# Performance work log

Measured on AMD Instinct MI355X. Metric: run time of the kernel, lower is better.

Reference implementation:

```python
import math
import jax, jax.numpy as jnp
from jax import lax
import numpy as np

D_MODEL = 2048
BATCH = 8
SEQ = 2048
DEPTH = 2

HEAD_DIM = 64
GROUP_WIDTH = D_MODEL // 4
D_MIX = 4 * GROUP_WIDTH
H_A = GROUP_WIDTH // HEAD_DIM
G_A = 2
CMP_BLK = 32
CMP_STRIDE = 16
CMP_HIDDEN = 128
SLC_BLK = 64
N_SEL = 8
WIN_A = 512
H_B = GROUP_WIDTH // HEAD_DIM
G_B = 2
WIN_B = 128
CONV_CH = GROUP_WIDTH
CONV_W = 3
H_D = GROUP_WIDTH // HEAD_DIM
DILATED = ((128, 1), (512, 4), (2048, 16))
NUM_BUCKETS = 32
MAX_DISTANCE = 2048
N_BIAS_HEADS = H_A + H_B + H_D
BLOCK = 128
RMS_EPS = 1e-6
NEG = -1e30
FORCE = 1e4

SEG_SIZES = (
    H_A * HEAD_DIM,
    G_A * HEAD_DIM, G_A * HEAD_DIM,
    G_A * HEAD_DIM, G_A * HEAD_DIM,
    G_A * HEAD_DIM, G_A * HEAD_DIM,
    3 * H_A,
    GROUP_WIDTH,
    H_B * HEAD_DIM, G_B * HEAD_DIM, G_B * HEAD_DIM, GROUP_WIDTH,
    CONV_CH, CONV_CH, CONV_CH, GROUP_WIDTH,
    H_D * HEAD_DIM, H_D * HEAD_DIM, H_D * HEAD_DIM, GROUP_WIDTH,
)
D_IN = sum(SEG_SIZES)


def rms_norm(x, w):
    xf = x.astype(jnp.float32)
    y = xf * lax.rsqrt(jnp.mean(xf * xf, axis=-1, keepdims=True) + RMS_EPS)
    return (y * w.astype(jnp.float32)).astype(x.dtype)


def t5_bucket(dist):
    exact = NUM_BUCKETS // 2
    d = jnp.maximum(dist, 0)
    large = exact + (jnp.log(jnp.maximum(d, exact).astype(jnp.float32) / exact)
                     / math.log(MAX_DISTANCE / exact) * (NUM_BUCKETS - exact)).astype(jnp.int32)
    return jnp.where(d < exact, d, jnp.minimum(large, NUM_BUCKETS - 1))


def masked_softmax(s, mask):
    s = jnp.where(mask, s, NEG)
    e = jnp.where(mask, jnp.exp(s - jnp.max(s, axis=-1, keepdims=True)), 0.0)
    return e / jnp.maximum(jnp.sum(e, axis=-1, keepdims=True), 1e-30)


def to_heads(t, n):
    b, s, _ = t.shape
    return t.reshape(b, s, n, HEAD_DIM).transpose(0, 2, 1, 3)


def from_heads(t):
    b, n, s, hd = t.shape
    return t.transpose(0, 2, 1, 3).reshape(b, s, n * hd)


def banded_attention(q, k, v, max_dist, bias_tab, dist_scale=1, sink=None):
    b, h, s, hd = q.shape
    hkv = k.shape[1]
    r = h // hkv
    nprev = -(-max_dist // BLOCK)
    nb = -(-s // BLOCK)
    sp = nb * BLOCK
    pad = sp - s
    qp = jnp.pad(q, ((0, 0), (0, 0), (0, pad), (0, 0)))
    kp = jnp.pad(k, ((0, 0), (0, 0), (nprev * BLOCK, pad), (0, 0))).reshape(b, hkv, nb + nprev, BLOCK, hd)
    vp = jnp.pad(v, ((0, 0), (0, 0), (nprev * BLOCK, pad), (0, 0))).reshape(b, hkv, nb + nprev, BLOCK, hd)
    kw = jnp.concatenate([kp[:, :, j:j + nb] for j in range(nprev + 1)], axis=3)
    vw = jnp.concatenate([vp[:, :, j:j + nb] for j in range(nprev + 1)], axis=3)
    wlen = (nprev + 1) * BLOCK
    qb = qp.reshape(b, hkv, r, nb, BLOCK, hd)
    sc = jnp.einsum('bgrcqd,bgckd->bgrcqk', qb, kw).astype(jnp.float32) * (hd ** -0.5)
    qi = jnp.arange(BLOCK)[:, None]
    kj = jnp.arange(wlen)[None, :]
    dist = qi - kj + nprev * BLOCK
    kpos = jnp.arange(nb)[:, None, None] * BLOCK + kj[None] - nprev * BLOCK
    mask = (dist >= 0)[None] & (dist <= max_dist)[None] & (kpos >= 0)
    bias = bias_tab[t5_bucket(dist * dist_scale)].astype(jnp.float32)
    bias = bias.transpose(2, 0, 1).reshape(hkv, r, BLOCK, wlen)[None, :, :, None]
    sc = jnp.where(mask, sc + bias, NEG)
    lse = jax.nn.logsumexp(sc, axis=-1)
    if sink is not None:
        lse = jnp.logaddexp(lse, sink.astype(jnp.float32).reshape(hkv, r)[None, :, :, None, None])
    p = jnp.exp(sc - lse[..., None])
    o = jnp.einsum('bgrcqk,bgckd->bgrcqd', p, vw).reshape(b, h, sp, hd)[:, :, :s]
    return o, lse.reshape(b, h, sp)[:, :, :s]


def nsa_mixer(q, kc, vc, ks, vs, kw, vw, gates, cmp_pos, cmp_w1, cmp_w2, bias_tab):
    b, h, s, hd = q.shape
    g = kc.shape[1]
    r = h // g
    scale = hd ** -0.5
    t_pos = jnp.arange(s)
    qg = q.reshape(b, g, r, s, hd)

    n_cmp = (s - CMP_BLK) // CMP_STRIDE + 1
    cmp_start = jnp.arange(n_cmp) * CMP_STRIDE
    tok = cmp_start[:, None] + jnp.arange(CMP_BLK)[None]

    def compress(t, pos, w1, w2):
        blocks = t[:, :, tok] + pos
        flat = blocks.reshape(b, g, n_cmp, CMP_BLK * hd)
        return jax.nn.silu(flat @ w1) @ w2

    kcmp = compress(kc, cmp_pos[0], cmp_w1[0], cmp_w2[0])
    vcmp = compress(vc, cmp_pos[1], cmp_w1[1], cmp_w2[1])
    dist_c = t_pos[:, None] - (cmp_start + CMP_BLK - 1)[None]
    bias_c = bias_tab[t5_bucket(dist_c)].astype(jnp.float32).transpose(2, 0, 1).reshape(g, r, s, n_cmp)
    sc = jnp.einsum('bgrsd,bgcd->bgrsc', qg, kcmp).astype(jnp.float32) * scale + bias_c
    p_cmp = masked_softmax(sc, dist_c >= 0)
    o_cmp = jnp.einsum('bgrsc,bgcd->bgrsd', p_cmp, vcmp).reshape(b, h, s, hd)

    n_slc = s // SLC_BLK
    n_sel = min(N_SEL, n_slc)
    slc_start = jnp.arange(n_slc) * SLC_BLK
    overlap = ((cmp_start[:, None] < slc_start[None] + SLC_BLK)
               & (cmp_start[:, None] + CMP_BLK > slc_start[None])).astype(jnp.float32)
    imp = jnp.einsum('bgrsc,cn->bgsn', p_cmp, overlap)
    cur = (t_pos // SLC_BLK)[:, None]
    blk = jnp.arange(n_slc)[None]
    forced = (blk == 0) | (blk == cur) | (blk == cur - 1)
    imp = jnp.where(blk > cur, NEG, jnp.where(forced, FORCE, imp))
    _, sel = lax.top_k(imp, n_sel)
    ksb = ks.reshape(b, g, n_slc, SLC_BLK, hd)
    vsb = vs.reshape(b, g, n_slc, SLC_BLK, hd)
    tab_g = bias_tab.reshape(NUM_BUCKETS, g, r).transpose(1, 0, 2)
    gather = jax.vmap(jax.vmap(lambda blocks, ids: blocks[ids]))
    n_tok = n_sel * SLC_BLK

    def sel_chunk(args):
        qc, idc, tq = args
        nq = tq.shape[0]
        kg = gather(ksb, idc).reshape(b, g, nq, n_tok, hd)
        vg = gather(vsb, idc).reshape(b, g, nq, n_tok, hd)
        kpos = (idc[..., None] * SLC_BLK + jnp.arange(SLC_BLK)).reshape(b, g, nq, n_tok)
        dist = tq[:, None] - kpos
        bias = jax.vmap(lambda tb, bk: tb[bk], in_axes=(0, 1), out_axes=1)(tab_g, t5_bucket(dist))
        bias = jnp.moveaxis(bias, -1, 2).astype(jnp.float32)
        sc_s = jnp.einsum('bgrqd,bgqtd->bgrqt', qc, kg).astype(jnp.float32) * scale + bias
        p = masked_softmax(sc_s, (dist >= 0)[:, :, None])
        return jnp.einsum('bgrqt,bgqtd->bgrqd', p, vg)

    nchunk = s // BLOCK
    q_ch = jnp.moveaxis(qg.reshape(b, g, r, nchunk, BLOCK, hd), 3, 0)
    id_ch = jnp.moveaxis(sel.reshape(b, g, nchunk, BLOCK, n_sel), 2, 0)
    t_ch = t_pos.reshape(nchunk, BLOCK)
    o_slc = lax.map(sel_chunk, (q_ch, id_ch, t_ch))
    o_slc = jnp.moveaxis(o_slc, 0, 3).reshape(b, h, s, hd)

    o_win, _ = banded_attention(q, kw, vw, WIN_A - 1, bias_tab)

    gt = jax.nn.sigmoid(gates.astype(jnp.float32)).reshape(b, s, 3, h).transpose(2, 0, 3, 1)[..., None]
    return gt[0] * o_cmp + gt[1] * o_slc + gt[2] * o_win


def short_conv_mixer(bg, cg, hx, conv_w):
    u = cg * hx
    y = lax.conv_general_dilated(u, conv_w[:, None, :].astype(u.dtype), window_strides=(1,),
                                 padding=[(CONV_W - 1, 0)], dimension_numbers=('NWC', 'WIO', 'NWC'),
                                 feature_group_count=u.shape[-1])
    return bg * y


def dilated_mixer(q, k, v, bias_tab):
    b, h, s, hd = q.shape
    outs, lses = [], []
    for window, dil in DILATED:
        def split(t):
            return t.reshape(b, h, s // dil, dil, hd).transpose(0, 3, 1, 2, 4).reshape(b * dil, h, s // dil, hd)
        o, lse = banded_attention(split(q), split(k), split(v), window // dil, bias_tab, dist_scale=dil)
        outs.append(o.reshape(b, dil, h, s // dil, hd).transpose(0, 2, 3, 1, 4).reshape(b, h, s, hd))
        lses.append(lse.reshape(b, dil, h, s // dil).transpose(0, 2, 3, 1).reshape(b, h, s))
    wts = jax.nn.softmax(jnp.stack(lses), axis=0)
    return jnp.einsum('pbhs,pbhsd->bhsd', wts, jnp.stack(outs))


def hybrid_layer(x, norm_w, w_in, w_out, conv_w, sinks, cmp_pos, cmp_w1, cmp_w2, rel_bias):
    hn = rms_norm(x, norm_w)
    proj = hn @ w_in
    offs = np.cumsum(SEG_SIZES)[:-1].tolist()
    (aq, akc, avc, aks, avs, akw, avw, agates, agate,
     bq, bk, bv, bgate, cb, cc, ch, cgate, dq, dk, dv, dgate) = jnp.split(proj, offs, axis=-1)

    o_a = nsa_mixer(to_heads(aq, H_A), to_heads(akc, G_A), to_heads(avc, G_A), to_heads(aks, G_A),
                    to_heads(avs, G_A), to_heads(akw, G_A), to_heads(avw, G_A), agates,
                    cmp_pos, cmp_w1, cmp_w2, rel_bias[:, :H_A])
    o_b, _ = banded_attention(to_heads(bq, H_B), to_heads(bk, G_B), to_heads(bv, G_B), WIN_B - 1,
                              rel_bias[:, H_A:H_A + H_B], sink=sinks)
    o_c = short_conv_mixer(cb, cc, ch, conv_w)
    o_d = dilated_mixer(to_heads(dq, H_D), to_heads(dk, H_D), to_heads(dv, H_D), rel_bias[:, H_A + H_B:])

    mix = jnp.concatenate([
        from_heads(o_a).astype(x.dtype) * jax.nn.silu(agate),
        from_heads(o_b).astype(x.dtype) * jax.nn.silu(bgate),
        o_c.astype(x.dtype) * jax.nn.silu(cgate),
        from_heads(o_d).astype(x.dtype) * jax.nn.silu(dgate),
    ], axis=-1)
    return x + (mix @ w_out).astype(x.dtype)


def setup_inputs(seed: int = 0) -> dict:
    key = jax.random.key(seed)
    ks = jax.random.split(key, 12)
    f32 = jnp.float32
    x = jax.random.normal(ks[0], (BATCH, SEQ, D_MODEL), f32)
    norm_w = 1.0 + 0.02 * jax.random.normal(ks[1], (DEPTH, D_MODEL), f32)
    w_in = jax.random.normal(ks[2], (DEPTH, D_MODEL, D_IN), f32) * D_MODEL ** -0.5
    w_out = jax.random.normal(ks[3], (DEPTH, D_MIX, D_MODEL), f32) * D_MIX ** -0.5
    conv_w = jax.random.normal(ks[4], (DEPTH, CONV_W, CONV_CH), f32) * CONV_W ** -0.5
    sinks = 0.5 * jax.random.normal(ks[5], (DEPTH, H_B), f32)
    cmp_pos = 0.1 * jax.random.normal(ks[6], (DEPTH, 2, CMP_BLK, HEAD_DIM), f32)
    cmp_w1 = jax.random.normal(ks[7], (DEPTH, 2, CMP_BLK * HEAD_DIM, CMP_HIDDEN), f32) * (CMP_BLK * HEAD_DIM) ** -0.5
    cmp_w2 = jax.random.normal(ks[8], (DEPTH, 2, CMP_HIDDEN, HEAD_DIM), f32) * CMP_HIDDEN ** -0.5
    rel_bias = 0.5 * jax.random.normal(ks[9], (NUM_BUCKETS, N_BIAS_HEADS), f32)
    final_norm_w = 1.0 + 0.02 * jax.random.normal(ks[10], (D_MODEL,), f32)
    return {"x": x, "norm_w": norm_w, "w_in": w_in, "w_out": w_out, "conv_w": conv_w,
            "sinks": sinks, "cmp_pos": cmp_pos, "cmp_w1": cmp_w1, "cmp_w2": cmp_w2,
            "rel_bias": rel_bias, "final_norm_w": final_norm_w}


def reference(x, norm_w, w_in, w_out, conv_w, sinks, cmp_pos, cmp_w1, cmp_w2, rel_bias, final_norm_w):
    for layer in range(DEPTH):
        x = hybrid_layer(x, norm_w[layer], w_in[layer], w_out[layer], conv_w[layer], sinks[layer],
                         cmp_pos[layer], cmp_w1[layer], cmp_w2[layer], rel_bias)
    return rms_norm(x, final_norm_w)
```

## Files before the change

### kernel.hip

```cpp
#include <hip/hip_runtime.h>
#include <cstdio>
#include <cstdint>

namespace pg8 {
#define PG8_LAS __attribute__((address_space(3)))
typedef unsigned short bf16_t;
typedef short bf16x8 __attribute__((ext_vector_type(8)));
typedef float f32x4 __attribute__((ext_vector_type(4)));
typedef unsigned u32x4 __attribute__((ext_vector_type(4)));
constexpr int BM = 256, BK = 64, HALF = 128, HTB = HALF * BK * 2  , STAGE_BYTES = 8 * HTB, NXCD = 8, WGM = 8;

__host__ __device__ __forceinline__ int lds_byte(int r, int c) { const int st = (r >> 4) * 2 + (c >> 5), rr = r & 15, cc = c & 31, ob = rr * 64 + cc * 2; return st * 1024 + (ob ^ (((ob >> 9) & 1) << 5)); }
__host__ __device__ __forceinline__ void stage_rc(int b, int& R, int& C) { const int st = b / 1024, sb = b % 1024, swz = sb ^ (((sb >> 9) & 1) << 5); R = (st >> 1) * 16 + swz / 64; C = (st & 1) * 32 + (swz % 64) / 2; }
__host__ __device__ __forceinline__ int perm32(int rho) { const int n = rho >> 4, i = rho & 15; return 8 * (i >> 2) + 4 * n + (i & 3); }

struct Unit { int pm, pn; };
struct Gemm { const bf16_t* A; const bf16_t* Bt; int M, N, K; };

struct StaticOrder {
    int nM, nN, nwg, G, c;
    __host__ __device__ void init(int M, int N, int G_, int c_) { nM = M / BM; nN = N / BM; nwg = nM * nN; G = G_; c = c_; }
    __host__ __device__ bool next(int i, Unit& u) const {
        const long L = (long)i * G + c; if (L >= nwg) return false;
        int wgid = (int)L; { const int q = nwg / NXCD, r = nwg % NXCD, xcd = wgid % NXCD, off = wgid / NXCD; wgid = (xcd < r ? xcd * (q + 1) : r * (q + 1) + (xcd - r) * q) + off; }
// ... 523 lines not shown
                float io = sc[kt][8 * gb + 3] + sc[kt][8 * gb + 4] + sc[kt][8 * gb + 5] + sc[kt][8 * gb + 6] + sc[kt][8 * gb + 7];
                ie += __shfl_xor(ie, 8); ie += __shfl_xor(ie, 16);
                io += __shfl_xor(io, 8); io += __shfl_xor(io, 16);
#pragma unroll
                for (int eo = 0; eo < 2; ++eo) {
                    const int n = 8 * kt + 2 * h + 4 * gb + eo;
                    const bool forced = n == 0 || n == cur || n == cur - 1;
                    const float v = forced ? 1e4f : (eo ? io : ie);
                    key[(kt * 2 + gb) * 2 + eo] = n > cur ? (unsigned)(31 - n) : ((((__float_as_uint(v) >> 5) + 1u) << 5) | (unsigned)(31 - n));
                }
            }
#pragma unroll 1
        for (int round = 0; round < 8; ++round) {
            unsigned lm = key[0];
#pragma unroll
            for (int i = 1; i < 16; ++i) lm = lm > key[i] ? lm : key[i];
            const unsigned pm = (unsigned)__shfl_xor((int)lm, 32);
            const unsigned best = lm > pm ? lm : pm;
            selmask |= 1u << (31 - (best & 31u));
#pragma unroll
            for (int i = 0; i < 16; ++i) key[i] = key[i] == best ? 0u : key[i];
        }
        const float g0 = sigmoidf(GT[rowq * 24 + 0 * 8 + head]);
#pragma unroll
        for (int r = 0; r < 16; ++r) { osc[r * 64 + lane] = oc[0][r] * g0; osc[(16 + r) * 64 + lane] = oc[1][r] * g0; }
    }
    const int ktd = t0 >> 5;
    const LAS float* tabp = tabh + (2047 - tc + 8 * h);
    {
        unsigned umask = selmask;
#pragma unroll
        for (int o = 1; o < 64; o <<= 1) umask |= (unsigned)__shfl_xor((int)umask, o);
        umask = __builtin_amdgcn_readfirstlane(umask);
        int c2 = lane & 31, h2 = lane >> 5; asm volatile("" : "+v"(c2), "+v"(h2));
        const bf16_t* kp = P + ((size_t)b * S + pi32(c2)) * LDP + C_AKS + g * 64 + 8 * h2;
        const bf16_t* vp = VT + (size_t)(VR_AVS + g * 64 + c2) * M + (size_t)b * S + 8 * h2;
        Soft st; soft_init(st);
        KVF cur, nxt;
        load_kv(cur, kp, LDP, vp, (size_t)32 * M, 32 * ktd);
        int kt = ktd;
        while (kt >= 0) {
            int nk = kt - 1;
            while (nk >= 0 && !((umask >> (nk >> 1)) & 1u)) --nk;
            if (nk >= 0) load_kv(nxt, kp, LDP, vp, (size_t)32 * M, 32 * nk);
            const int D0 = tc - 32 * kt - 8 * h;
            const bool rowsel = (selmask >> (kt >> 1)) & 1u;
            if (kt == ktd) tile_step<true, false, true>(st, cur, qf, tabp, 32 * kt, D0, 0, rowsel);
            else tile_step<false, false, true>(st, cur, qf, tabp, 32 * kt, D0, 0, rowsel);
            if (nk >= 0) cur = nxt;
            kt = nk;
        }
        const float l = st.l + __shfl_xor(st.l, 32);
        const float g1 = sigmoidf(GT[rowq * 24 + 1 * 8 + head]) / l;
#pragma unroll
        for (int r = 0; r < 16; ++r) { osc[r * 64 + lane] += st.o[0][r] * g1; osc[(16 + r) * 64 + lane] += st.o[1][r] * g1; }
    }
    {
        int c2 = lane & 31, h2 = lane >> 5; asm volatile("" : "+v"(c2), "+v"(h2));
        const bf16_t* kp = P + ((size_t)b * S + pi32(c2)) * LDP + C_AKW + g * 64 + 8 * h2;
        const bf16_t* vp = VT + (size_t)(VR_AVW + g * 64 + c2) * M + (size_t)b * S + 8 * h2;
        Soft st; soft_init(st);
        const int ktlo = (t0 - 511 > 0 ? t0 - 511 : 0) >> 5;
        KVF cur, nxt;
        load_kv(cur, kp, LDP, vp, (size_t)32 * M, 32 * ktd);
        for (int kt = ktd; kt >= ktlo; --kt) {
            if (kt > ktlo) load_kv(nxt, kp, LDP, vp, (size_t)32 * M, 32 * (kt - 1));
            const int D0 = tc - 32 * kt - 8 * h;
            if (kt == ktd) tile_step<true, false, false>(st, cur, qf, tabp, 32 * kt, D0, 0, true);
            else if (32 * kt < t0 + 7 - 511) tile_step<false, true, false>(st, cur, qf, tabp, 32 * kt, D0, 511, true);
            else tile_step<false, false, false>(st, cur, qf, tabp, 32 * kt, D0, 0, true);
            if (kt > ktlo) cur = nxt;
        }
        const float l = st.l + __shfl_xor(st.l, 32);
        const float g2 = sigmoidf(GT[rowq * 24 + 2 * 8 + head]) / l;
#pragma unroll
        for (int r = 0; r < 16; ++r) { st.o[0][r] = osc[r * 64 + lane] + st.o[0][r] * g2; st.o[1][r] = osc[(16 + r) * 64 + lane] + st.o[1][r] * g2; }
        int c3 = lane & 31; asm volatile("" : "+v"(c3));
        const size_t rowq3 = (size_t)b * S + t0 + (c3 & 7); const int head3 = g * 4 + (c3 >> 3);
        store_rows(st.o, 1.f, P + rowq3 * LDP + C_AGATE + head3 * 64, MIX + rowq3 * DM + head3 * 64, h2);
    }
}


typedef __attribute__((address_space(1))) unsigned gu32;
constexpr size_t WS_CTL = 0; constexpr size_t CTL_ZERO_BYTES = 64 * 1024; constexpr int CW_BAR = 1024;
constexpr int MISC_OFF = LDS_BYTES - 128;
#define XB_TMO      128
#define XB_XCNT(j)  (256  + 64 * (j))
#define XB_XSUB(j)  (1280 + 64 * (j))
#define XB_XGEN(j)  (2304 + 64 * (j))
#define XB_TOP      3328
#define XB_TOPGEN   3392
#define XCD_BAR_WORDS 3456
#define XB_SPIN_CAP (1u << 18)

__device__ __forceinline__ unsigned xb_ld(unsigned* p)              { return __hip_atomic_load(p, __ATOMIC_RELAXED, __HIP_MEMORY_SCOPE_AGENT); }
__device__ __forceinline__ unsigned xb_add(unsigned* p, unsigned v) { return __hip_atomic_fetch_add(p, v, __ATOMIC_RELAXED, __HIP_MEMORY_SCOPE_AGENT); }
__device__ __forceinline__ unsigned xb_xcc_id() { return (unsigned)__builtin_amdgcn_s_getreg((3 << 11) | 20) & 0xFu; }
#define XB_SPIN(cond, bar) do { unsigned _sp = 0; while (cond) { __builtin_amdgcn_s_sleep(1); \
    if ((++_sp & 255u) == 0u) { if (xb_ld(&(bar)[XB_TMO])) break; if (_sp > XB_SPIN_CAP) { atomicAdd(&(bar)[XB_TMO], 1u); break; } } } } while (0)

struct XcdBarrier {
    unsigned* bar; unsigned x;
    volatile LAS unsigned* st;
};

__device__ __forceinline__ XcdBarrier xcd_barrier_post(unsigned* bar, volatile LAS unsigned* st) {
    XcdBarrier b; b.bar = bar; b.x = xb_xcc_id(); b.st = st;
    if (threadIdx.x == 0) (void)xb_add(&bar[XB_XCNT(b.x)], 1u);
    return b;
}
__device__ __forceinline__ void xcd_barrier_complete(unsigned* bar, unsigned x, unsigned& nloc, unsigned& nx) {
    const unsigned G = gridDim.x * gridDim.y * gridDim.z;
    unsigned sum, cnt, mine, sp = 0u;
    for (;;) {
        sum = 0u; cnt = 0u; mine = 0u;
#pragma unroll
        for (unsigned j = 0; j < 16; ++j) { const unsigned c = xb_ld(&bar[XB_XCNT(j)]); sum += c; cnt += (c > 0u) ? 1u : 0u; mine = (j == x) ? c : mine; }
        if (sum == G) break;
        __builtin_amdgcn_s_sleep(1);
        if ((++sp & 255u) == 0u) { if (xb_ld(&bar[XB_TMO])) break; if (sp > XB_SPIN_CAP) { atomicAdd(&bar[XB_TMO], 1u); break; } }
    }
    nloc = mine > 0u ? mine : 1u; nx = cnt > 0u ? cnt : 1u;
}

__device__ __forceinline__ void xcd_barrier(const XcdBarrier& b) {
    asm volatile("s_waitcnt vmcnt(0)" ::: "memory");
    __syncthreads();
    if (threadIdx.x == 0) {
        unsigned* bar = b.bar;
        __builtin_amdgcn_s_waitcnt(0);
        unsigned nloc = b.st[0], nx = b.st[1];
        if (nloc == 0u) { xcd_barrier_complete(bar, b.x, nloc, nx); b.st[0] = nloc; b.st[1] = nx; }
        const unsigned old = xb_add(&bar[XB_XSUB(b.x)], 1u);
        const unsigned gen = old / nloc;
        if (old + 1u == (gen + 1u) * nloc) {
            __builtin_amdgcn_fence(__ATOMIC_RELEASE, "agent");
            asm volatile("s_waitcnt vmcnt(0)" ::: "memory");
            const unsigned og = xb_add(&bar[XB_TOP], 1u);
            const unsigned tg = og / nx;
            if (og + 1u == (tg + 1u) * nx) xb_add(&bar[XB_TOPGEN], 1u);
            else XB_SPIN(xb_ld(&bar[XB_TOPGEN]) == tg, bar);
            __builtin_amdgcn_fence(__ATOMIC_ACQUIRE, "agent");
            xb_add(&bar[XB_XGEN(b.x)], 1u);
            asm volatile("s_waitcnt vmcnt(0)" ::: "memory");
        } else {
            XB_SPIN(xb_ld(&bar[XB_XGEN(b.x)]) == gen, bar);
            __builtin_amdgcn_fence(__ATOMIC_ACQUIRE, "agent");
            asm volatile("s_waitcnt vmcnt(0)" ::: "memory");
        }
    }
    __syncthreads();
}


#define LAUNDER_S(x)
#define PH_COMMON \
    int tid_ = threadIdx.x; asm volatile("" : "+v"(tid_)); const int tid = tid_, lane = tid & 63, wib = __builtin_amdgcn_readfirstlane(tid >> 6); \
    const int G = gridDim.x; const int gthreads = G * NT, gtid = blockIdx.x * NT + tid; const int gwaves = G * NWAVES, gwave = blockIdx.x * NWAVES + wib; \
    unsigned char* ws = prm.ws; asm volatile("" : "+s"(ws)); (void)lane; (void)gthreads; (void)gtid; (void)gwaves; (void)gwave; (void)ws;

__device__ __forceinline__ void phase_prologue(const Params& prm, LAS unsigned char* ldsb) {
    PH_COMMON
    float* biasd = (float*)(ws + WS_BIASD); bf16_t* WG = (bf16_t*)(ws + WS_WG);
    bf16_t* WINT = (bf16_t*)(ws + WS_WIN); bf16_t* WOUTT = (bf16_t*)(ws + WS_WOUT); bf16_t* XB = (bf16_t*)(ws + WS_XB);
    for (int i = gtid; i < 24 * 2048; i += gthreads) { const int h = i >> 11, d = i & 2047; biasd[i] = prm.rel_bias[t5_bucket(d) * 24 + h]; }
    {
        float* img = (float*)(ws + WS_IMG);
        for (int i = gtid; i < 8 * 2048; i += gthreads) { const int h = i >> 11, d = 2047 - (i & 2047);
            img[i] = prm.rel_bias[t5_bucket(d) * 24 + h] * LOG2E;
            const int mult = (d <= 128 ? 1 : 0) + (((d & 3) == 0 && d <= 512) ? 1 : 0) + ((d & 15) == 0 ? 1 : 0);
            img[8 * 2048 + i] = mult == 0 ? -INFINITY : prm.rel_bias[t5_bucket(d) * 24 + 16 + h] * LOG2E + (mult == 1 ? 0.f : (mult == 2 ? 1.f : 1.5849625007211562f)); }
        for (int i = gtid; i < 8 * 256; i += gthreads) { const int h = i >> 8, d = 255 - (i & 255); img[16 * 2048 + i] = prm.rel_bias[t5_bucket(d) * 24 + 8 + h] * LOG2E; }
    }
    for (int i = gtid; i < DEPTH * 32 * 2048; i += gthreads) { const int k = i & 2047, j = (i >> 11) & 31, l = i >> 16;
        WG[i] = j < 24 ? f2bf(prm.w_in[(size_t)l * DM * DIN + (size_t)k * DIN + SRC_GATES + j] * prm.norm_w[l * DM + k]) : (bf16_t)0; }
    {
        bf16_t* W1T = (bf16_t*)(ws + WS_W1T); bf16_t* W2T = (bf16_t*)(ws + WS_W2T); float* PB = (float*)(ws + WS_PB);
        for (int i = gtid; i < 4 * 2048 * 128; i += gthreads) { const int j = i & 127, k = (i >> 7) & 2047, lw = i >> 18;
            const int kk = (lw & 1) ? ((k & 63) * 32 + (k >> 6)) : k;
            W1T[((size_t)lw * 128 + j) * 2048 + kk] = f2bf(prm.cmp_w1[((size_t)lw * 2048 + k) * 128 + j]); }
        for (int i = gtid; i < 4 * 128 * 64; i += gthreads) { const int e = i & 63, j = (i >> 6) & 127, lw = i >> 13; W2T[((size_t)lw * 64 + e) * 128 + j] = f2bf(prm.cmp_w2[((size_t)lw * 128 + j) * 64 + e]); }
        for (int o = gwave; o < 4 * 128; o += gwaves) { const int j = o & 127, lw = o >> 7; float a = 0.f;
            for (int k = lane; k < 2048; k += 64) a += prm.cmp_pos[(size_t)lw * 2048 + k] * prm.cmp_w1[((size_t)lw * 2048 + k) * 128 + j];
            a = wave_sum(a); if (lane == 0) PB[o] = a; }
    }
    {
        LAS float* scr = (LAS float*)(ldsb + wib * 16384);
        constexpr int I_IN = 32 * (NW_IN / 32), I_OUT = 32 * (DM / 32);
        for (int it = gwave; it < DEPTH * (I_IN + I_OUT); it += gwaves) {
            const int l = it / (I_IN + I_OUT); int r = it % (I_IN + I_OUT);
            if (r < I_IN) { const int nb = r % (NW_IN / 32), kb = r / (NW_IN / 32);
                transpose_item(prm.w_in + (size_t)l * DM * DIN, DM, DIN, src_col_of(32 * nb) - 32 * nb, prm.norm_w + l * DM, WINT + (size_t)l * NW_IN * DM, scr, kb, nb, lane); }
            else { r -= I_IN; const int nb = r % (DM / 32), kb = r / (DM / 32);
                transpose_item(prm.w_out + (size_t)l * DM * DM, DM, DM, 0, nullptr, WOUTT + (size_t)l * DM * DM, scr, kb, nb, lane); }
        }
    }
    for (int row = gwave; row < M; row += gwaves) rms_row_to_bf16(prm.x + (size_t)row * DM, XB + (size_t)row * DM, lane);
}

__device__ __forceinline__ void phase_inproj(const Params& prm, int layer, LAS unsigned char* ldsb) {
    LAUNDER_S(layer);
    unsigned char* ws = prm.ws; asm volatile("" : "+s"(ws));
    const bf16_t* W = (const bf16_t*)(ws + WS_WIN) + (size_t)layer * NW_IN * DM;
    {
        pg8::Gemm g{(const bf16_t*)(ws + WS_XB), W, M, LDP, DM}; pg8::StaticOrder So; So.init(M, LDP, (int)gridDim.x, (int)blockIdx.x);
        pg8::EpiBf16 E{(bf16_t*)(ws + WS_P), LDP};
        pg8::gemm_phase<pg8::EpiBf16, pg8::StaticOrder, true, true>(ldsb, g, So, E);
    }
    {
        pg8::Gemm g{W + (size_t)LDP * DM, (const bf16_t*)(ws + WS_XB), NVT, M, DM}; pg8::StaticOrder So; So.init(NVT, M, (int)gridDim.x, (int)blockIdx.x);
        pg8::EpiBf16 E{(bf16_t*)(ws + WS_VT), M};
        pg8::gemm_phase<pg8::EpiBf16, pg8::StaticOrder, true, true>(ldsb, g, So, E);
    }
}
__device__ __forceinline__ void phase_outproj(const Params& prm, int layer, LAS unsigned char* ldsb) {
    LAUNDER_S(layer);
    unsigned char* ws = prm.ws; asm volatile("" : "+s"(ws));
    const float* xin = layer == 0 ? prm.x : prm.out;
    pg8::Gemm g{(const bf16_t*)(ws + WS_MIX), (const bf16_t*)(ws + WS_WOUT) + (size_t)layer * DM * DM, M, DM, DM}; pg8::StaticOrder So; So.init(M, DM, (int)gridDim.x, (int)blockIdx.x);
    pg8::EpiResid E{xin, prm.out, DM};
    pg8::gemm_phase<pg8::EpiResid, pg8::StaticOrder, true, true>(ldsb, g, So, E);
}
__device__ __forceinline__ void phase_gates(const Params& prm, int layer, LAS unsigned char* ldsb) {
    LAUNDER_S(layer);
    PH_COMMON
    const bf16_t* XB = (const bf16_t*)(ws + WS_XB); float* GT = (float*)(ws + WS_G);
    const bf16_t* wg = (const bf16_t*)(ws + WS_WG) + (size_t)layer * 32 * 2048;
    const int c = lane & 31, h = lane >> 5, kq = wib & 3, half = wib >> 2;
    LAS float* red = (LAS float*)ldsb + wib * 1024;
    for (int blk = blockIdx.x; blk < M / 64; blk += G) {
        const int row0 = blk * 64 + half * 32;
        const bf16_t* ap = XB + (size_t)(row0 + c) * DM + kq * 512 + 8 * h;
        const bf16_t* bp = wg + (size_t)c * DM + kq * 512 + 8 * h;
        f32x16 acc;
#pragma unroll
        for (int r = 0; r < 16; ++r) acc[r] = 0.f;
#pragma unroll 8
        for (int s = 0; s < 32; ++s) acc = __builtin_amdgcn_mfma_f32_32x32x16_bf16(*(const abf16x8*)(ap + 16 * s), *(const abf16x8*)(bp + 16 * s), acc, 0, 0, 0);
#pragma unroll
        for (int r = 0; r < 16; ++r) red[r * 64 + lane] = acc[r];
        __syncthreads();
// ... 29 lines not shown
        } else {
            const bf16_t* src = VT + (size_t)(VR_AVC + g * 64) * M + (size_t)(b * S + 16 * cc) + 8 * h;
#pragma unroll 8
            for (int s = 0; s < 64; ++s) { const int ks = kh * 64 + s;
                acc = __builtin_amdgcn_mfma_f32_32x32x16_bf16(*(const abf16x8*)(w1 + 16 * s), *(const abf16x8*)(src + (size_t)(ks >> 1) * M + (ks & 1) * 16), acc, 0, 0, 0); }
        }
#pragma unroll
        for (int r = 0; r < 16; ++r) red[wib * 1024 + r * 64 + lane] = acc[r];
        __syncthreads();
        if (wib < 4) {
            const float* pb = (const float*)(ws + WS_PB) + lw * 128;
#pragma unroll
            for (int r = 0; r < 16; ++r) { const int j = jt * 32 + (r & 3) + 8 * (r >> 2) + 4 * h;
                hid[j * 32 + c] = silu(red[wib * 1024 + r * 64 + lane] + red[(wib + 4) * 1024 + r * 64 + lane] + pb[j]); }
        }
        __syncthreads();
        if (wib < 2) {
            const bf16_t* w2 = (const bf16_t*)(ws + WS_W2T) + ((size_t)lw * 64 + wib * 32 + c) * 128 + 8 * h;
            f32x16 o;
#pragma unroll
            for (int r = 0; r < 16; ++r) o[r] = 0.f;
#pragma unroll
            for (int s = 0; s < 8; ++s) {
                u32x4_t_ w; const LAS float* hp = hid + (16 * s + 8 * h) * 32 + c;
                w.x = cvtpk(hp[0], hp[32]); w.y = cvtpk(hp[64], hp[96]); w.z = cvtpk(hp[128], hp[160]); w.w = cvtpk(hp[192], hp[224]);
                o = __builtin_amdgcn_mfma_f32_32x32x16_bf16(*(const abf16x8*)(w2 + 16 * s), __builtin_bit_cast(abf16x8, w), o, 0, 0, 0);
            }
            const int cw = ct * 32 + c;
            if (which == 0) {
                bf16_t* dst = KCMP + ((size_t)(b * 2 + g) * 128 + cw) * 64 + wib * 32 + 4 * h;
#pragma unroll
                for (int rg = 0; rg < 4; ++rg) { uint2 w; w.x = cvtpk(o[4 * rg], o[4 * rg + 1]); w.y = cvtpk(o[4 * rg + 2], o[4 * rg + 3]); *(uint2*)(dst + 8 * rg) = w; }
            } else {
                bf16_t* dst = VCMPT + ((size_t)(b * 2 + g) * 64 + wib * 32 + 4 * h) * 128 + cw;
#pragma unroll
                for (int r = 0; r < 16; ++r) dst[(size_t)((r & 3) + 8 * (r >> 2)) * 128] = f2bf(o[r]);
            }
        }
        __syncthreads();
    }
}
typedef unsigned u32x4_t __attribute__((ext_vector_type(4)));
__device__ __forceinline__ void phase_mix_ab(const Params& prm, int layer, LAS unsigned char* ldsb) {
    LAUNDER_S(layer);
    PH_COMMON
    {
        const u32x4_t* src = (const u32x4_t*)(ws + WS_IMG); LAS u32x4_t* dst = (LAS u32x4_t*)ldsb;
        for (int i = tid; i < 65536 / 16; i += NT) dst[i] = src[i];
        for (int i = tid; i < 8192 / 16; i += NT) dst[65536 / 16 + i] = src[131072 / 16 + i];
        __syncthreads();
    }
    const float* GT = (const float*)(ws + WS_G); const bf16_t* KCMP = (const bf16_t*)(ws + WS_CMP); const bf16_t* VCMPT = KCMP + (size_t)NB * 2 * 128 * 64;
    const bf16_t* P = (const bf16_t*)(ws + WS_P); bf16_t* MIX = (bf16_t*)(ws + WS_MIX); const bf16_t* VT = (const bf16_t*)(ws + WS_VT);
    const LAS float* tabA = (const LAS float*)(ldsb + OFF_TA);
    LAS float* osc = (LAS float*)(ldsb + OFF_OSC + wib * 8192);
    for (int pr = gwave; pr < NB * 2 * 128; pr += gwaves) {
        const int bg = pr >> 7, qa = pr & 127;
#pragma unroll 1
        for (int k = 0; k < 2; ++k) unit_A(P, VT, KCMP, VCMPT, GT, MIX, tabA, osc, bg >> 1, bg & 1, k ? 255 - qa : qa, lane);
    }
}
__device__ __forceinline__ void phase_mix_b(const Params& prm, int layer, LAS unsigned char* ldsb) {
    LAUNDER_S(layer);
    PH_COMMON
    const bf16_t* P = (const bf16_t*)(ws + WS_P); bf16_t* MIX = (bf16_t*)(ws + WS_MIX); const bf16_t* VT = (const bf16_t*)(ws + WS_VT);
    const float* sinks = prm.sinks + layer * 8;
    const LAS float* tabB = (const LAS float*)(ldsb + OFF_TB);
#pragma unroll 1
    for (int u = gwave; u < NB * 2 * 256; u += gwaves) unit_B(P, VT, MIX, tabB, sinks, u >> 9, (u >> 8) & 1, u & 255, lane);
}
__device__ __forceinline__ void phase_mix_d(const Params& prm, LAS unsigned char* ldsb) {
    PH_COMMON
    {
        const u32x4_t* src = (const u32x4_t*)(ws + WS_IMG + 65536); LAS u32x4_t* dst = (LAS u32x4_t*)(ldsb + OFF_TD);
        for (int i = tid; i < 65536 / 16; i += NT) dst[i] = src[i];
        __syncthreads();
    }
    const bf16_t* P = (const bf16_t*)(ws + WS_P); bf16_t* MIX = (bf16_t*)(ws + WS_MIX); const bf16_t* VT = (const bf16_t*)(ws + WS_VT);
    const LAS float* tabD = (const LAS float*)(ldsb + OFF_TD);
    for (int pr = gwave; pr < NB * 8 * 32; pr += gwaves) {
        const int bh = pr >> 5, qa = pr & 31;
#pragma unroll 1
        for (int k = 0; k < 2; ++k) unit_D(P, VT, MIX, tabD, bh >> 3, bh & 7, k ? 63 - qa : qa, lane);
    }
}
__device__ __forceinline__ void unpack8(const uint4 w, float (&f)[8]) {
    f[0] = __uint_as_float(w.x << 16); f[1] = __uint_as_float(w.x & 0xffff0000u); f[2] = __uint_as_float(w.y << 16); f[3] = __uint_as_float(w.y & 0xffff0000u);
    f[4] = __uint_as_float(w.z << 16); f[5] = __uint_as_float(w.z & 0xffff0000u); f[6] = __uint_as_float(w.w << 16); f[7] = __uint_as_float(w.w & 0xffff0000u);
}
__device__ __forceinline__ void phase_conv(const Params& prm, int layer) {
    LAUNDER_S(layer);
    PH_COMMON
    const bf16_t* P = (const bf16_t*)(ws + WS_P); bf16_t* MIX = (bf16_t*)(ws + WS_MIX);
    const float* convw = prm.conv_w + layer * 3 * 512;
    for (int i = gtid; i < M * 64; i += gthreads) {
        const int c0 = (i & 63) * 8, row = i >> 6, t = row & (S - 1);
        const bf16_t* pr = P + (size_t)row * LDP;
        float cb[8], cg[8], a[8], bb[8], y[8];
        unpack8(*(const uint4*)(pr + C_CB + c0), cb); unpack8(*(const uint4*)(pr + C_CGATE + c0), cg);
        unpack8(*(const uint4*)(pr + C_CC + c0), a); unpack8(*(const uint4*)(pr + C_CH + c0), bb);
#pragma unroll
        for (int j = 0; j < 8; ++j) y[j] = convw[2 * 512 + c0 + j] * a[j] * bb[j];
        if (t >= 1) { unpack8(*(const uint4*)(pr + C_CC + c0 - LDP), a); unpack8(*(const uint4*)(pr + C_CH + c0 - LDP), bb);
#pragma unroll
            for (int j = 0; j < 8; ++j) y[j] += convw[1 * 512 + c0 + j] * a[j] * bb[j]; }
        if (t >= 2) { unpack8(*(const uint4*)(pr + C_CC + c0 - 2 * LDP), a); unpack8(*(const uint4*)(pr + C_CH + c0 - 2 * LDP), bb);
#pragma unroll
            for (int j = 0; j < 8; ++j) y[j] += convw[0 * 512 + c0 + j] * a[j] * bb[j]; }
        uint4 w;
        w.x = cvtpk(cb[0] * y[0] * silu(cg[0]), cb[1] * y[1] * silu(cg[1])); w.y = cvtpk(cb[2] * y[2] * silu(cg[2]), cb[3] * y[3] * silu(cg[3]));
        w.z = cvtpk(cb[4] * y[4] * silu(cg[4]), cb[5] * y[5] * silu(cg[5])); w.w = cvtpk(cb[6] * y[6] * silu(cg[6]), cb[7] * y[7] * silu(cg[7]));
        *(uint4*)(MIX + (size_t)row * DM + 1024 + c0) = w;
    }
}
__device__ __forceinline__ void phase_xb(const Params& prm) {
    PH_COMMON
    bf16_t* XB = (bf16_t*)(ws + WS_XB);
    for (int row = gwave; row < M; row += gwaves) rms_row_to_bf16(prm.out + (size_t)row * DM, XB + (size_t)row * DM, lane);
}
__device__ __forceinline__ void phase_final(const Params& prm) {
    PH_COMMON
    for (int row = gwave; row < M; row += gwaves) {
        float4* xr = (float4*)(prm.out + (size_t)row * DM);
        float4 v[8]; float s = 0.f;
#pragma unroll
        for (int j = 0; j < 8; ++j) { v[j] = xr[lane + 64 * j]; s += v[j].x * v[j].x + v[j].y * v[j].y + v[j].z * v[j].z + v[j].w * v[j].w; }
        s = wave_sum(s);
        const float r = rsqrtf(s * (1.f / DM) + 1e-6f);
#pragma unroll
        for (int j = 0; j < 8; ++j) { const float4 w = ((const float4*)prm.final_norm_w)[lane + 64 * j];
            xr[lane + 64 * j] = make_float4(v[j].x * r * w.x, v[j].y * r * w.y, v[j].z * r * w.z, v[j].w * r * w.w); }
    }
}

#ifndef REP_PRO
#define REP_PRO 1
#endif
#ifndef REP_INP
#define REP_INP 1
#endif
#ifndef REP_GAT
#define REP_GAT 1
#endif
#ifndef REP_CMP
#define REP_CMP 1
#endif
#ifndef REP_MAB
#define REP_MAB 1
#endif
#ifndef REP_MB
#define REP_MB 1
#endif
#ifndef REP_MD
#define REP_MD 1
#endif
#ifndef REP_CNV
#define REP_CNV 1
#endif
#ifndef REP_SYNC
#define REP_SYNC 1
#endif
#define REPEAT(n) _Pragma("unroll 1") for (int rep_ = 0; rep_ < (n); ++rep_)
__global__ void __launch_bounds__(NT, 2) fwd_kernel(Params prm) {
    extern __shared__ __attribute__((aligned(16))) unsigned char lds_raw[];
    LAS unsigned char* ldsb = (LAS unsigned char*)lds_raw;
    volatile LAS unsigned* MISC = (volatile LAS unsigned*)(ldsb + MISC_OFF);
    if (threadIdx.x < 32) MISC[threadIdx.x] = 0u;
    __syncthreads();
    const XcdBarrier bar = xcd_barrier_post((unsigned*)(prm.ws + WS_CTL) + CW_BAR, MISC + 8);
#define GRID_SYNC() xcd_barrier(bar)
    REPEAT(REP_PRO) { phase_prologue(prm, ldsb); __syncthreads(); }
    REPEAT(REP_SYNC) GRID_SYNC();
#pragma unroll
    for (int layer = 0; layer < DEPTH; ++layer) {
        REPEAT(REP_INP) phase_inproj(prm, layer, ldsb);
        REPEAT(REP_GAT) phase_gates(prm, layer, ldsb);
        GRID_SYNC();
        REPEAT(REP_CMP) phase_compress(prm, layer, ldsb);
        GRID_SYNC();
        REPEAT(REP_MAB) { phase_mix_ab(prm, layer, ldsb); __syncthreads(); }
        REPEAT(REP_MB) phase_mix_b(prm, layer, ldsb);
        __syncthreads();
        REPEAT(REP_MD) { phase_mix_d(prm, ldsb); __syncthreads(); }
        REPEAT(REP_CNV) phase_conv(prm, layer);
        GRID_SYNC();
        phase_outproj(prm, layer, ldsb);
        GRID_SYNC();
        if (layer + 1 < DEPTH) { phase_xb(prm); GRID_SYNC(); }
    }
    phase_final(prm);
}

extern "C" void kernel_launch(void* const* d_in, const int* in_sizes, int n_in, void* d_out, int out_size, void* d_ws, size_t ws_size, hipStream_t stream) {
    static int grid_blocks = 0;
    if (!grid_blocks) {
        int dev = 0, cus = 0, per_cu = 0;
        (void)hipGetDevice(&dev);
        (void)hipDeviceGetAttribute(&cus, hipDeviceAttributeMultiprocessorCount, dev);
        if (hipFuncSetAttribute((const void*)fwd_kernel, hipFuncAttributeMaxDynamicSharedMemorySize, LDS_BYTES) != hipSuccess) fprintf(stderr, "kernel_launch: hipFuncSetAttribute failed\n");
        (void)hipOccupancyMaxActiveBlocksPerMultiprocessor(&per_cu, fwd_kernel, NT, LDS_BYTES);
        if (per_cu < 1) fprintf(stderr, "kernel_launch: occupancy query says %d blocks per CU\n", per_cu);
        grid_blocks = cus;
        if (ws_size < WS_END) fprintf(stderr, "kernel_launch: workspace too small: %zu < %zu\n", ws_size, (size_t)WS_END);
    }
    Params p{};
    p.x = (const float*)d_in[0]; p.norm_w = (const float*)d_in[1]; p.w_in = (const float*)d_in[2]; p.w_out = (const float*)d_in[3];
    p.conv_w = (const float*)d_in[4]; p.sinks = (const float*)d_in[5]; p.cmp_pos = (const float*)d_in[6]; p.cmp_w1 = (const float*)d_in[7];
    p.cmp_w2 = (const float*)d_in[8]; p.rel_bias = (const float*)d_in[9]; p.final_norm_w = (const float*)d_in[10];
    p.out = (float*)d_out; p.ws = (unsigned char*)d_ws;
    if (hipMemsetAsync((char*)d_ws + WS_CTL, 0, CTL_ZERO_BYTES, stream) != hipSuccess) { fprintf(stderr, "kernel_launch: memset of the control words failed\n"); return; }
    hipLaunchKernelGGL(fwd_kernel, dim3(grid_blocks), dim3(NT), LDS_BYTES, stream, p);
    hipError_t e = hipPeekAtLastError();
    if (e != hipSuccess) fprintf(stderr, "launch failed: %s (grid %d)\n", hipGetErrorString(e), grid_blocks);
}
```

Measured before the change: 2.330 ms.

## Share K/V tiles across block waves via double-buffered LDS rounds in attention mixers

Replaces the per-wave attention units for groups A, B and D with block-cooperative versions. The eight waves of a block handle neighbouring query tiles of the same head group and stage shared 64-key K/V rounds into swizzled, double-buffered LDS with register prefetch, in place of each wave streaming its own K/V from global memory. A uses a block-wide union of selected blocks. Block indices are also remapped so that consecutive virtual blocks spread across XCDs. The intent is to cut redundant global/L2 K/V traffic, at the cost of added __syncthreads, LDS pressure and load imbalance, since waves must step through rounds that only some of them need.

```diff
diff --git a/kernel.hip b/kernel.hip
--- a/kernel.hip
+++ b/kernel.hip
@@ -629,6 +629,235 @@
 }
 
 
+constexpr int KVB = 8192, KVROUND = 2 * KVB;
+struct StageRegs { u32x4_t_ k, v; };
+__device__ __forceinline__ void stage_load(StageRegs& sr, const bf16_t* kg, size_t krs, const bf16_t* vg, int R, int tid) {
+    const int row = tid >> 3, ch = tid & 7;
+    sr.k = *(const u32x4_t_*)(kg + (size_t)(64 * R + row) * krs + ch * 8);
+    sr.v = *(const u32x4_t_*)(vg + (size_t)row * M + 64 * R + ch * 8);
+}
+__device__ __forceinline__ void stage_write(const StageRegs& sr, LAS unsigned char* kvb, int tid) {
+    const int row = tid >> 3, ch = tid & 7;
+    const int off = row * 128 + ((ch ^ ((row >> 1) & 7)) << 4);
+    *(LAS u32x4_t_*)(kvb + off) = sr.k; *(LAS u32x4_t_*)(kvb + KVB + off) = sr.v;
+}
+__device__ __forceinline__ void frag_read(KVF& f, const LAS unsigned char* kvb, int j, int lane) {
+    const int i = lane & 31, h = lane >> 5;
+    const int rr = 32 * j + pi32(i), sw = (rr >> 1) & 7;
+#pragma unroll
+    for (int s = 0; s < 4; ++s) f.k[s] = *(const LAS abf16x8*)(kvb + rr * 128 + (((2 * s + h) ^ sw) << 4));
+#pragma unroll
+    for (int dh = 0; dh < 2; ++dh) { const int dim = i + 32 * dh, swv = (dim >> 1) & 7;
+#pragma unroll
+        for (int s2 = 0; s2 < 2; ++s2) f.v[dh * 2 + s2] = *(const LAS abf16x8*)(kvb + KVB + dim * 128 + (((4 * j + 2 * s2 + h) ^ swv) << 4)); }
+}
+#define ROUND_LOOP(rm_, kg_, krs_, vg_, kvbase_, tid_, lane_, ...) do { \
+    unsigned rm__ = (rm_); int R__ = 31 - __builtin_clz(rm__); int bs__ = 0; StageRegs sr__; \
+    stage_load(sr__, kg_, krs_, vg_, R__, tid_); stage_write(sr__, (kvbase_), tid_); __syncthreads(); \
+    for (;;) { rm__ &= ~(1u << R__); const int Rn__ = rm__ ? 31 - __builtin_clz(rm__) : -1; \
+        if (Rn__ >= 0) stage_load(sr__, kg_, krs_, vg_, Rn__, tid_); \
+        { const LAS unsigned char* kvb__ = (kvbase_) + bs__ * KVROUND; const int R = R__; \
+          _Pragma("unroll 1") for (int j = 1; j >= 0; --j) { const int kt = 2 * R + j; __VA_ARGS__ } } \
+        if (Rn__ < 0) break; \
+        stage_write(sr__, (kvbase_) + (bs__ ^ 1) * KVROUND, tid_); __syncthreads(); bs__ ^= 1; R__ = Rn__; } \
+    __syncthreads(); } while (0)
+
+__device__ __forceinline__ void bunit_D(const bf16_t* P, const bf16_t* VT, bf16_t* MIX, const LAS float* tabD1  , LAS unsigned char* kvbase, int b, int head, int qb, int tid, int wib) {
+    int lane = tid & 63; asm volatile("" : "+v"(lane));
+    const int c = lane & 31, h = lane >> 5, qt = 8 * qb + wib, tc = qt * 32 + c;
+    const size_t rowq = (size_t)b * S + tc;
+    abf16x8 qf[4];
+#pragma unroll
+    for (int s = 0; s < 4; ++s) qf[s] = *(const abf16x8*)(P + rowq * LDP + C_DQ + head * 64 + 16 * s + 8 * h);
+    const bf16_t* kg = P + (size_t)b * S * LDP + C_DK + head * 64;
+    const bf16_t* vg = VT + (size_t)(VR_DV + head * 64) * M + (size_t)b * S;
+    const LAS float* tabp = tabD1 + (2047 - tc + 8 * h);
+    Soft st; soft_init(st);
+    const unsigned rm = 0xffffffffu >> (31 - (4 * qb + 3));
+    ROUND_LOOP(rm, kg, (size_t)LDP, vg, kvbase, tid, lane,
+        if (kt <= qt) { KVF f; frag_read(f, kvb__, j, lane); const int D0 = tc - 32 * kt - 8 * h;
+            if (kt == qt) tile_step<true, false, false>(st, f, qf, tabp, 32 * kt, D0, 0, true);
+            else tile_step<false, false, false>(st, f, qf, tabp, 32 * kt, D0, 0, true); }
+    );
+    const float l = st.l + __shfl_xor(st.l, 32);
+    store_rows(st.o, 1.f / l, P + rowq * LDP + C_DGATE + head * 64, MIX + rowq * DM + 1536 + head * 64, h);
+}
+
+__device__ __forceinline__ void bunit_B(const bf16_t* P, const bf16_t* VT, bf16_t* MIX, const LAS float* tabB, const float* sinks, LAS unsigned char* kvbase, int b, int g, int q64, int tid, int wib) {
+    int lane = tid & 63; asm volatile("" : "+v"(lane));
+    const int c = lane & 31, h = lane >> 5, hh = c >> 3, qi = c & 7, t0 = 64 * q64 + 8 * wib, tc = t0 + qi, head = g * 4 + hh;
+    const size_t rowq = (size_t)b * S + tc;
+    abf16x8 qf[4];
+#pragma unroll
+    for (int s = 0; s < 4; ++s) qf[s] = *(const abf16x8*)(P + rowq * LDP + C_BQ + head * 64 + 16 * s + 8 * h);
+    const bf16_t* kg = P + (size_t)b * S * LDP + C_BK + g * 64;
+    const bf16_t* vg = VT + (size_t)(VR_BV + g * 64) * M + (size_t)b * S;
+    const LAS float* tabp = tabB + head * 256 + (255 - tc + 8 * h);
+    Soft st; soft_init(st);
+    const int ktd = t0 >> 5, ktlo = (t0 - 127 > 0 ? t0 - 127 : 0) >> 5;
+    const int Rlo = (64 * q64 - 127 > 0 ? 64 * q64 - 127 : 0) >> 6;
+    const unsigned rm = (0xffffffffu >> (31 - q64)) & (0xffffffffu << Rlo);
+    ROUND_LOOP(rm, kg, (size_t)LDP, vg, kvbase, tid, lane,
+        if (kt <= ktd && kt >= ktlo) { KVF f; frag_read(f, kvb__, j, lane); const int D0 = tc - 32 * kt - 8 * h;
+            if (kt == ktd) tile_step<true, false, false>(st, f, qf, tabp, 32 * kt, D0, 0, true);
+            else tile_step<false, true, false>(st, f, qf, tabp, 32 * kt, D0, 127, true); }
+    );
+    const float l = st.l + __shfl_xor(st.l, 32) + __builtin_amdgcn_exp2f(sinks[head] * LOG2E - st.m);
+    store_rows(st.o, 1.f / l, P + rowq * LDP + C_BGATE + head * 64, MIX + rowq * DM + 512 + head * 64, h);
+}
+
+__device__ __forceinline__ void bunit_A(const bf16_t* P, const bf16_t* VT, const bf16_t* KCMP, const bf16_t* VCMPT, const float* GT, bf16_t* MIX, const LAS float* tabA4, LAS float* osc  ,
+                                        volatile LAS unsigned* um  , LAS unsigned char* kvbase, int b, int g, int q64, int tid, int wib) {
+    int lane = tid & 63; asm volatile("" : "+v"(lane));
+    const int c = lane & 31, h = lane >> 5, hh = c >> 3, qi = c & 7, t0 = 64 * q64 + 8 * wib, tc = t0 + qi, head = g * 4 + hh;
+    const size_t rowq = (size_t)b * S + tc;
+    abf16x8 qf[4];
+#pragma unroll
+    for (int s = 0; s < 4; ++s) qf[s] = *(const abf16x8*)(P + rowq * LDP + C_AQ + head * 64 + 16 * s + 8 * h);
+    const LAS float* tabh = tabA4 + hh * 2048;
+    unsigned selmask = 0u;
+    {
+        const int ncv = tc >= 31 ? ((tc - 31) >> 4) + 1 : 0;
+        const bf16_t* kp = KCMP + ((size_t)(b * 2 + g) * 128 + pi32(c)) * 64 + 8 * h;
+        const bf16_t* vp = VCMPT + ((size_t)(b * 2 + g) * 64 + c) * 128 + 8 * h;
+        const LAS float* tabp = tabh + (2047 - tc + 31 + 128 * h);
+        float sc[4][16]; float mx = -INFINITY;
+#pragma unroll
+        for (int kt = 0; kt < 4; ++kt) {
+            f32x16 acc;
+#pragma unroll
+            for (int r = 0; r < 16; ++r) acc[r] = 0.f;
+#pragma unroll
+            for (int s = 0; s < 4; ++s) acc = __builtin_amdgcn_mfma_f32_32x32x16_bf16(*(const abf16x8*)(kp + (size_t)(32 * kt) * 64 + 16 * s), qf[s], acc, 0, 0, 0);
+#pragma unroll
+            for (int r = 0; r < 16; ++r) {
+                const int ko = (r & 7) + 16 * (r >> 3);
+                const bool ok = 32 * kt + 8 * h + ko < ncv;
+                const float tb = tabp[512 * kt + 16 * ko];
+                const float x = ok ? fmaf(acc[r], SCL, tb) : -INFINITY;
+                sc[kt][r] = x; mx = fmaxf(mx, x);
+            }
+            asm volatile("" ::: "memory");
+        }
+        mx = fmaxf(mx, __shfl_xor(mx, 32)); mx = fmaxf(mx, -1e30f);
+        float sum = 0.f;
+#pragma unroll
+        for (int kt = 0; kt < 4; ++kt)
+#pragma unroll
+            for (int r = 0; r < 16; ++r) { sc[kt][r] = __builtin_amdgcn_exp2f(sc[kt][r] - mx); sum += sc[kt][r]; }
+        sum += __shfl_xor(sum, 32);
+        const float inv = 1.f / fmaxf(sum, 1e-30f);
+        f32x16 oc[2];
+#pragma unroll
+        for (int r = 0; r < 16; ++r) { oc[0][r] = 0.f; oc[1][r] = 0.f; }
+#pragma unroll
+        for (int kt = 0; kt < 4; ++kt) {
+#pragma unroll
+            for (int r = 0; r < 16; ++r) sc[kt][r] *= inv;
+            abf16x8 pf[2];
+#pragma unroll
+            for (int s2 = 0; s2 < 2; ++s2) {
+                u32x4_t_ w; w.x = cvtpk(sc[kt][8 * s2 + 0], sc[kt][8 * s2 + 1]); w.y = cvtpk(sc[kt][8 * s2 + 2], sc[kt][8 * s2 + 3]); w.z = cvtpk(sc[kt][8 * s2 + 4], sc[kt][8 * s2 + 5]); w.w = cvtpk(sc[kt][8 * s2 + 6], sc[kt][8 * s2 + 7]);
+                pf[s2] = __builtin_bit_cast(abf16x8, w);
+            }
+#pragma unroll
+            for (int dh = 0; dh < 2; ++dh)
+#pragma unroll
+                for (int s2 = 0; s2 < 2; ++s2) oc[dh] = __builtin_amdgcn_mfma_f32_32x32x16_bf16(*(const abf16x8*)(vp + (size_t)dh * 32 * 128 + 32 * kt + 16 * s2), pf[s2], oc[dh], 0, 0, 0);
+            asm volatile("" ::: "memory");
+        }
+        float x7[4], x15[4];
+#pragma unroll
+        for (int kt = 0; kt < 4; ++kt) { x7[kt] = __shfl_xor(sc[kt][7], 32); x15[kt] = __shfl_xor(sc[kt][15], 32); }
+        unsigned key[16];
+        const int cur = q64;
+#pragma unroll
+        for (int kt = 0; kt < 4; ++kt)
+#pragma unroll
+            for (int gb = 0; gb < 2; ++gb) {
+                const float pl0 = gb == 0 ? (kt > 0 ? x15[kt > 0 ? kt - 1 : 0] : 0.f) : x7[kt];
+                const float pl1 = gb == 0 ? x7[kt] : x15[kt];
+                const float prevlast = h ? pl1 : pl0;
+                float ie = prevlast + sc[kt][8 * gb + 0] + sc[kt][8 * gb + 1] + sc[kt][8 * gb + 2] + sc[kt][8 * gb + 3];
+                float io = sc[kt][8 * gb + 3] + sc[kt][8 * gb + 4] + sc[kt][8 * gb + 5] + sc[kt][8 * gb + 6] + sc[kt][8 * gb + 7];
+                ie += __shfl_xor(ie, 8); ie += __shfl_xor(ie, 16);
+                io += __shfl_xor(io, 8); io += __shfl_xor(io, 16);
+#pragma unroll
+                for (int eo = 0; eo < 2; ++eo) {
+                    const int n = 8 * kt + 2 * h + 4 * gb + eo;
+                    const bool forced = n == 0 || n == cur || n == cur - 1;
+                    const float v = forced ? 1e4f : (eo ? io : ie);
+                    key[(kt * 2 + gb) * 2 + eo] = n > cur ? (unsigned)(31 - n) : ((((__float_as_uint(v) >> 5) + 1u) << 5) | (unsigned)(31 - n));
+                }
+            }
+#pragma unroll 1
+        for (int round = 0; round < 8; ++round) {
+            unsigned lm = key[0];
+#pragma unroll
+            for (int i = 1; i < 16; ++i) lm = lm > key[i] ? lm : key[i];
+            const unsigned pm = (unsigned)__shfl_xor((int)lm, 32);
+            const unsigned best = lm > pm ? lm : pm;
+            selmask |= 1u << (31 - (best & 31u));
+#pragma unroll
+            for (int i = 0; i < 16; ++i) key[i] = key[i] == best ? 0u : key[i];
+        }
+        const float g0 = sigmoidf(GT[rowq * 24 + 0 * 8 + head]);
+#pragma unroll
+        for (int r = 0; r < 16; ++r) { osc[r * 64 + lane] = oc[0][r] * g0; osc[(16 + r) * 64 + lane] = oc[1][r] * g0; }
+    }
+    const int ktd = t0 >> 5;
+    unsigned umask = selmask;
+#pragma unroll
+    for (int o = 1; o < 64; o <<= 1) umask |= (unsigned)__shfl_xor((int)umask, o);
+    umask = __builtin_amdgcn_readfirstlane(umask) & (0xffffffffu >> (31 - q64));
+    if (lane == 0) um[wib] = umask;
+    __syncthreads();
+    unsigned bmask = 0u;
+#pragma unroll
+    for (int w = 0; w < 8; ++w) bmask |= um[w];
+    bmask = __builtin_amdgcn_readfirstlane(bmask);
+    {
+        int h2 = lane >> 5; asm volatile("" : "+v"(h2));
+        const LAS float* tabp = tabh + (2047 - tc + 8 * h2);
+        const bf16_t* kg = P + (size_t)b * S * LDP + C_AKS + g * 64;
+        const bf16_t* vg = VT + (size_t)(VR_AVS + g * 64) * M + (size_t)b * S;
+        Soft st; soft_init(st);
+        ROUND_LOOP(bmask, kg, (size_t)LDP, vg, kvbase, tid, lane,
+            if (((umask >> R) & 1u) && kt <= ktd) { KVF f; frag_read(f, kvb__, j, lane); const int D0 = tc - 32 * kt - 8 * h2;
+                const bool rowsel = (selmask >> R) & 1u;
+                if (kt == ktd) tile_step<true, false, true>(st, f, qf, tabp, 32 * kt, D0, 0, rowsel);
+                else tile_step<false, false, true>(st, f, qf, tabp, 32 * kt, D0, 0, rowsel); }
+        );
+        const float l = st.l + __shfl_xor(st.l, 32);
+        const float g1 = sigmoidf(GT[rowq * 24 + 1 * 8 + head]) / l;
+#pragma unroll
+        for (int r = 0; r < 16; ++r) { osc[r * 64 + lane] += st.o[0][r] * g1; osc[(16 + r) * 64 + lane] += st.o[1][r] * g1; }
+    }
+    {
+        int h2 = lane >> 5; asm volatile("" : "+v"(h2));
+        const LAS float* tabp = tabh + (2047 - tc + 8 * h2);
+        const bf16_t* kg = P + (size_t)b * S * LDP + C_AKW + g * 64;
+        const bf16_t* vg = VT + (size_t)(VR_AVW + g * 64) * M + (size_t)b * S;
+        Soft st; soft_init(st);
+        const int ktlo = (t0 - 511 > 0 ? t0 - 511 : 0) >> 5;
+        const int Rlo = (64 * q64 - 511 > 0 ? 64 * q64 - 511 : 0) >> 6;
+        const unsigned rm = (0xffffffffu >> (31 - q64)) & (0xffffffffu << Rlo);
+        ROUND_LOOP(rm, kg, (size_t)LDP, vg, kvbase, tid, lane,
+            if (kt <= ktd && kt >= ktlo) { KVF f; frag_read(f, kvb__, j, lane); const int D0 = tc - 32 * kt - 8 * h2;
+                if (kt == ktd) tile_step<true, false, false>(st, f, qf, tabp, 32 * kt, D0, 0, true);
+                else if (32 * kt < t0 + 7 - 511) tile_step<false, true, false>(st, f, qf, tabp, 32 * kt, D0, 511, true);
+                else tile_step<false, false, false>(st, f, qf, tabp, 32 * kt, D0, 0, true); }
+        );
+        const float l = st.l + __shfl_xor(st.l, 32);
+        const float g2 = sigmoidf(GT[rowq * 24 + 2 * 8 + head]) / l;
+#pragma unroll
+        for (int r = 0; r < 16; ++r) { st.o[0][r] = osc[r * 64 + lane] + st.o[0][r] * g2; st.o[1][r] = osc[(16 + r) * 64 + lane] + st.o[1][r] * g2; }
+        int c3 = lane & 31; asm volatile("" : "+v"(c3));
+        const size_t rowq3 = (size_t)b * S + t0 + (c3 & 7); const int head3 = g * 4 + (c3 >> 3);
+        store_rows(st.o, 1.f, P + rowq3 * LDP + C_AGATE + head3 * 64, MIX + rowq3 * DM + head3 * 64, h2);
+    }
+}
+
 typedef __attribute__((address_space(1))) unsigned gu32;
 constexpr size_t WS_CTL = 0; constexpr size_t CTL_ZERO_BYTES = 64 * 1024; constexpr int CW_BAR = 1024;
 constexpr int MISC_OFF = LDS_BYTES - 128;
@@ -704,7 +933,8 @@
 #define LAUNDER_S(x)
 #define PH_COMMON \
     int tid_ = threadIdx.x; asm volatile("" : "+v"(tid_)); const int tid = tid_, lane = tid & 63, wib = __builtin_amdgcn_readfirstlane(tid >> 6); \
-    const int G = gridDim.x; const int gthreads = G * NT, gtid = blockIdx.x * NT + tid; const int gwaves = G * NWAVES, gwave = blockIdx.x * NWAVES + wib; \
+    const int G = gridDim.x; const int vblk = (G & 7) == 0 ? (int)(blockIdx.x & 7) * (G >> 3) + (int)(blockIdx.x >> 3) : (int)blockIdx.x;     \
+    const int gthreads = G * NT, gtid = vblk * NT + tid; const int gwaves = G * NWAVES, gwave = vblk * NWAVES + wib; \
     unsigned char* ws = prm.ws; asm volatile("" : "+s"(ws)); (void)lane; (void)gthreads; (void)gtid; (void)gwaves; (void)gwave; (void)ws;
 
 __device__ __forceinline__ void phase_prologue(const Params& prm, LAS unsigned char* ldsb) {
@@ -900,6 +1130,48 @@
         const int bh = pr >> 5, qa = pr & 31;
 #pragma unroll 1
         for (int k = 0; k < 2; ++k) unit_D(P, VT, MIX, tabD, bh >> 3, bh & 7, k ? 63 - qa : qa, lane);
+    }
+}
+
+constexpr int L1_TA = 0, L1_TB = 32768, L1_OSC = 40960, L1_UM = 106496, L1_KV = 106752;
+__device__ __forceinline__ void phase_mix_ab2(const Params& prm, int layer, LAS unsigned char* ldsb) {
+    LAUNDER_S(layer);
+    PH_COMMON
+    const float* GT = (const float*)(ws + WS_G); const bf16_t* KCMP = (const bf16_t*)(ws + WS_CMP); const bf16_t* VCMPT = KCMP + (size_t)NB * 2 * 128 * 64;
+    const bf16_t* P = (const bf16_t*)(ws + WS_P); bf16_t* MIX = (bf16_t*)(ws + WS_MIX); const bf16_t* VT = (const bf16_t*)(ws + WS_VT);
+    const float* sinks = prm.sinks + layer * 8;
+    {
+        const u32x4_t* src = (const u32x4_t*)(ws + WS_IMG + 131072); LAS u32x4_t* dst = (LAS u32x4_t*)(ldsb + L1_TB);
+        for (int i = tid; i < 8192 / 16; i += NT) dst[i] = src[i];
+    }
+    for (int pair = vblk; pair < 256; pair += G) {
+        const int bg = pair >> 4, qa = pair & 15;
+        __syncthreads();
+        {
+            const u32x4_t* src = (const u32x4_t*)(ws + WS_IMG + (size_t)(bg & 1) * 32768); LAS u32x4_t* dst = (LAS u32x4_t*)(ldsb + L1_TA);
+            for (int i = tid; i < 32768 / 16; i += NT) dst[i] = src[i];
+        }
+        __syncthreads();
+#pragma unroll 1
+        for (int k = 0; k < 2; ++k)
+            bunit_A(P, VT, KCMP, VCMPT, GT, MIX, (const LAS float*)(ldsb + L1_TA), (LAS float*)(ldsb + L1_OSC + wib * 8192), (volatile LAS unsigned*)(ldsb + L1_UM), ldsb + L1_KV, bg >> 1, bg & 1, k ? 31 - qa : qa, tid, wib);
+    }
+#pragma unroll 1
+    for (int u = vblk; u < 512; u += G) bunit_B(P, VT, MIX, (const LAS float*)(ldsb + L1_TB), sinks, ldsb + L1_KV, u >> 6, (u >> 5) & 1, u & 31, tid, wib);
+}
+__device__ __forceinline__ void phase_mix_d2(const Params& prm, LAS unsigned char* ldsb) {
+    PH_COMMON
+    const bf16_t* P = (const bf16_t*)(ws + WS_P); bf16_t* MIX = (bf16_t*)(ws + WS_MIX); const bf16_t* VT = (const bf16_t*)(ws + WS_VT);
+    for (int pair = vblk; pair < 256; pair += G) {
+        const int bh = pair >> 2, qa = pair & 3;
+        __syncthreads();
+        {
+            const u32x4_t* src = (const u32x4_t*)(ws + WS_IMG + 65536 + (size_t)(bh & 7) * 8192); LAS u32x4_t* dst = (LAS u32x4_t*)ldsb;
+            for (int i = tid; i < 8192 / 16; i += NT) dst[i] = src[i];
+        }
+        __syncthreads();
+#pragma unroll 1
+        for (int k = 0; k < 2; ++k) bunit_D(P, VT, MIX, (const LAS float*)ldsb, ldsb + 8192, bh >> 3, bh & 7, k ? 7 - qa : qa, tid, wib);
     }
 }
 __device__ __forceinline__ void unpack8(const uint4 w, float (&f)[8]) {
@@ -996,10 +1268,8 @@
         GRID_SYNC();
         REPEAT(REP_CMP) phase_compress(prm, layer, ldsb);
         GRID_SYNC();
-        REPEAT(REP_MAB) { phase_mix_ab(prm, layer, ldsb); __syncthreads(); }
-        REPEAT(REP_MB) phase_mix_b(prm, layer, ldsb);
-        __syncthreads();
-        REPEAT(REP_MD) { phase_mix_d(prm, ldsb); __syncthreads(); }
+        REPEAT(REP_MAB) { phase_mix_ab2(prm, layer, ldsb); __syncthreads(); }
+        REPEAT(REP_MD) { phase_mix_d2(prm, ldsb); __syncthreads(); }
         REPEAT(REP_CNV) phase_conv(prm, layer);
         GRID_SYNC();
         phase_outproj(prm, layer, ldsb);
```

Measured after the change: 2.099 ms. 9.9% less time.
